# Performance work log

Hardware: AMD Instinct MI355X
Metric: run time of the kernel (lower is better)

Reference implementation:

```python
import jax
import jax.numpy as jnp
from jax import lax
import numpy as np

D_MODEL = 1024
BATCH = 16
SEQ = 2048
DEPTH = 2

CTX_LEN = 256
GRID_W = 64
HEAD_DIM = 64

NA_HEADS = 6
NA_WIN_ROWS = 8
NA_WIN_COLS = 16

GLA_HEADS = 4
GLA_DK = 32
GLA_DV = 64
GLA_RANK = 16
GLA_GATE_NORM = 16.0
GLA_CHUNK = 64

GQA_Q_HEADS = 6
GQA_KV_HEADS = 2
GQA_REP = GQA_Q_HEADS // GQA_KV_HEADS
Q_BLOCK = 128
ROPE_THETA = 10000.0
ROPE_AXIS_PAIRS = HEAD_DIM // 4

FFN_HIDDEN = ((8 * D_MODEL + 3 * 256 - 1) // (3 * 256)) * 256

NA_W = NA_HEADS * HEAD_DIM
GLA_KW = GLA_HEADS * GLA_DK
GLA_VW = GLA_HEADS * GLA_DV
GQA_QW = GQA_Q_HEADS * HEAD_DIM
GQA_KVW = GQA_KV_HEADS * HEAD_DIM
MIX_W = NA_W + GLA_VW + GQA_QW
IN_WIDTHS = (NA_W, NA_W, NA_W, GLA_KW, GLA_KW, GLA_VW, GLA_VW, 2 * GLA_RANK, GQA_QW, GQA_KVW, GQA_KVW)
IN_COLS = sum(IN_WIDTHS)
IN_SPLITS = [int(s) for s in np.cumsum(IN_WIDTHS)[:-1]]

DEEPNORM_ALPHA = (2.0 * DEPTH) ** 0.25
DEEPNORM_BETA = (8.0 * DEPTH) ** -0.25
LN_EPS = 1e-5
RMS_EPS = 1e-6


def layer_norm(x, g, b):
    xf = x.astype(jnp.float32)
    mu = jnp.mean(xf, axis=-1, keepdims=True)
    var = jnp.mean(jnp.square(xf - mu), axis=-1, keepdims=True)
    return ((xf - mu) * lax.rsqrt(var + LN_EPS) * g + b).astype(x.dtype)


def rms_norm(x, w):
    xf = x.astype(jnp.float32)
    ms = jnp.mean(jnp.square(xf), axis=-1, keepdims=True)
    return (xf * lax.rsqrt(ms + RMS_EPS) * w).astype(x.dtype)


def modulate(x, shift, scale):
    return x * (1 + scale) + shift


def to_heads(t, n_heads):
    b, n, _ = t.shape
    return t.reshape(b, n, n_heads, -1).transpose(0, 2, 1, 3)


def merge_heads(t):
    b, h, n, d = t.shape
    return t.transpose(0, 2, 1, 3).reshape(b, n, h * d)


def flip_seq(t):
    return jnp.flip(t, axis=2)


def axial_rope_tables(n_tokens):
    t = jnp.arange(n_tokens)
    row = (t // GRID_W).astype(jnp.float32)
    col = (t % GRID_W).astype(jnp.float32)
    inv_freq = ROPE_THETA ** (-jnp.arange(ROPE_AXIS_PAIRS, dtype=jnp.float32) / ROPE_AXIS_PAIRS)
    ang_r = row[:, None] * inv_freq
    ang_c = col[:, None] * inv_freq
    ang = jnp.concatenate([ang_r, ang_r, ang_c, ang_c], axis=-1)
    return jnp.cos(ang), jnp.sin(ang)


def apply_axial_rope(x, cos, sin):
    xf = x.astype(jnp.float32)
    x1, x2, x3, x4 = jnp.split(xf, 4, axis=-1)
    rot = jnp.concatenate([-x2, x1, -x4, x3], axis=-1)
    return (xf * cos + rot * sin).astype(x.dtype)


def context_attention(q, k, v):
    s = jnp.einsum('bgrqd,bgkd->bgrqk', q, k, preferred_element_type=jnp.float32) * (q.shape[-1] ** -0.5)
    p = jax.nn.softmax(s, axis=-1).astype(v.dtype)
    return jnp.einsum('bgrqk,bgkd->bgrqd', p, v)


def neighborhood_attention(q, k, v, k_ctx, v_ctx, rpb):
    B, H, N, d = q.shape
    rows = N // GRID_W
    wr = min(NA_WIN_ROWS, rows)
    scale = d ** -0.5
    qg = q.reshape(B, H, rows, GRID_W, d)
    kg = k.reshape(B, H, rows, GRID_W, d)
    vg = v.reshape(B, H, rows, GRID_W, d)
    cols = jnp.arange(GRID_W)
    col_start = jnp.clip(cols - NA_WIN_COLS // 2, 0, GRID_W - NA_WIN_COLS)
    col_in = (cols[None, :] >= col_start[:, None]) & (cols[None, :] < col_start[:, None] + NA_WIN_COLS)
    dc_idx = jnp.clip(cols[None, :] - cols[:, None], -(NA_WIN_COLS - 1), NA_WIN_COLS - 1) + (NA_WIN_COLS - 1)

    def row_block(r):
        rs = jnp.clip(r - wr // 2, 0, rows - wr)
        q_r = lax.dynamic_index_in_dim(qg, r, axis=2, keepdims=False)
        k_s = lax.dynamic_slice_in_dim(kg, rs, wr, axis=2)
        v_s = lax.dynamic_slice_in_dim(vg, rs, wr, axis=2)
        dr_idx = rs + jnp.arange(wr) - r + (NA_WIN_ROWS - 1)
        bias = rpb[:, dr_idx[None, :, None], dc_idx[:, None, :]]
        s_lat = jnp.einsum('bhqd,bhrkd->bhqrk', q_r, k_s, preferred_element_type=jnp.float32) * scale + bias.astype(jnp.float32)
        s_lat = jnp.where(col_in[:, None, :], s_lat, -jnp.inf).reshape(B, H, GRID_W, wr * GRID_W)
        s_ctx = jnp.einsum('bhqd,bhcd->bhqc', q_r, k_ctx, preferred_element_type=jnp.float32) * scale
        p = jax.nn.softmax(jnp.concatenate([s_lat, s_ctx], axis=-1), axis=-1).astype(v.dtype)
        p_lat = p[..., : wr * GRID_W].reshape(B, H, GRID_W, wr, GRID_W)
        p_ctx = p[..., wr * GRID_W:]
        return jnp.einsum('bhqrk,bhrkd->bhqd', p_lat, v_s) + jnp.einsum('bhqc,bhcd->bhqd', p_ctx, v_ctx)

    o = lax.map(row_block, jnp.arange(rows))
    return o.transpose(1, 2, 0, 3, 4).reshape(B, H, N, d)


def gqa_latent_attention(q, k, v, k_ctx, v_ctx):
    B, G, R, N, d = q.shape
    nb = N // Q_BLOCK
    keys = jnp.concatenate([k, k_ctx], axis=2)
    vals = jnp.concatenate([v, v_ctx], axis=2)
    qb = q.reshape(B, G, R, nb, Q_BLOCK, d).transpose(3, 0, 1, 2, 4, 5)

    def block(q_blk):
        s = jnp.einsum('bgrqd,bgkd->bgrqk', q_blk, keys, preferred_element_type=jnp.float32) * (d ** -0.5)
        p = jax.nn.softmax(s, axis=-1).astype(vals.dtype)
        return jnp.einsum('bgrqk,bgkd->bgrqd', p, vals)

    o = lax.map(block, qb)
    return o.transpose(1, 2, 3, 0, 4, 5).reshape(B, G * R, N, d)


def gla_log_gates(lr, wa2, ba):
    B, N, _ = lr.shape
    z = jnp.einsum('bner,erk->ebnk', lr.reshape(B, N, 2, GLA_RANK), wa2) + ba[:, None, None, :]
    la = jax.nn.log_sigmoid(z.astype(jnp.float32)) / GLA_GATE_NORM
    la = la.reshape(2, B, N, GLA_HEADS, GLA_DK).transpose(0, 1, 3, 2, 4)
    return la[0], la[1]


def gla_chunked(q, k, v, log_a, s0):
    B, H, N, dk = q.shape
    dv = v.shape[-1]
    nc = N // GLA_CHUNK

    def to_chunks(t):
        return t.astype(jnp.float32).reshape(B, H, nc, GLA_CHUNK, t.shape[-1]).transpose(2, 0, 1, 3, 4)

    causal = jnp.tril(jnp.ones((GLA_CHUNK, GLA_CHUNK), dtype=bool))

    def step(S, xs):
        qi, ki, vi, gi = xs
        b = jnp.cumsum(gi, axis=-2)
        b_last = b[..., -1:, :]
        diff = b[..., :, None, :] - b[..., None, :, :]
        decay = jnp.exp(jnp.where(causal[:, :, None], diff, -jnp.inf))
        A = jnp.einsum('bhtd,bhsd,bhtsd->bhts', qi, ki, decay)
        o = jnp.einsum('bhts,bhsv->bhtv', A, vi) + jnp.einsum('bhtd,bhdv->bhtv', qi * jnp.exp(b), S)
        S = jnp.exp(b_last)[..., 0, :, None] * S + jnp.einsum('bhsd,bhsv->bhdv', ki * jnp.exp(b_last - b), vi)
        return S, o

    S, o = lax.scan(step, s0.astype(jnp.float32), (to_chunks(q), to_chunks(k), to_chunks(v), to_chunks(log_a)))
    return o.transpose(1, 2, 0, 3, 4).reshape(B, H, N, dv).astype(v.dtype), S


def gla_final_state(k, v, log_a):
    b = jnp.cumsum(log_a.astype(jnp.float32), axis=2)
    w = jnp.exp(b[:, :, -1:, :] - b)
    return jnp.einsum('bhsd,bhsv->bhdv', k.astype(jnp.float32) * w, v.astype(jnp.float32))


def gla_bidirectional(q, k, v, la_f, la_b, s_f, s_b):
    o_f, s_f_end = gla_chunked(q, k, v, la_f, s_f)
    o_b, s_b_end = gla_chunked(flip_seq(q), flip_seq(k), flip_seq(v), flip_seq(la_b), s_b)
    return o_f + flip_seq(o_b), s_f_end, s_b_end


def gla_output(o, norm_w, g):
    return merge_heads(rms_norm(o, norm_w)) * jax.nn.silu(g)


def token_mixers(u, uc, w_in, rpb, gla_wa2, gla_ba, gla_norm_w, q_norm_w, k_norm_w, rope_cos, rope_sin, ctx_out):
    B, N, _ = u.shape
    (na_q, na_k, na_v, gl_q, gl_k, gl_v, gl_g, gl_lr, ga_q, ga_k, ga_v) = jnp.split(u @ w_in, IN_SPLITS, axis=-1)
    (na_qc, na_kc, na_vc, gl_qc, gl_kc, gl_vc, gl_gc, gl_lrc, ga_qc, ga_kc, ga_vc) = jnp.split(uc @ w_in, IN_SPLITS, axis=-1)

    k_na_c = to_heads(na_kc, NA_HEADS)
    v_na_c = to_heads(na_vc, NA_HEADS)
    o_na = neighborhood_attention(to_heads(na_q, NA_HEADS), to_heads(na_k, NA_HEADS), to_heads(na_v, NA_HEADS), k_na_c, v_na_c, rpb)

    la_f, la_b = gla_log_gates(gl_lr, gla_wa2, gla_ba)
    la_fc, la_bc = gla_log_gates(gl_lrc, gla_wa2, gla_ba)
    k_gl_c = to_heads(gl_kc, GLA_HEADS)
    v_gl_c = to_heads(gl_vc, GLA_HEADS)
    if ctx_out:
        s0 = jnp.zeros((B, GLA_HEADS, GLA_DK, GLA_DV), jnp.float32)
        q_gl_c = to_heads(gl_qc, GLA_HEADS) * GLA_DK ** -0.5
        oc_gl, s_f, s_b = gla_bidirectional(q_gl_c, k_gl_c, v_gl_c, la_fc, la_bc, s0, s0)
    else:
        s_f = gla_final_state(k_gl_c, v_gl_c, la_fc)
        s_b = gla_final_state(flip_seq(k_gl_c), flip_seq(v_gl_c), flip_seq(la_bc))
    o_gl, _, _ = gla_bidirectional(to_heads(gl_q, GLA_HEADS) * GLA_DK ** -0.5, to_heads(gl_k, GLA_HEADS), to_heads(gl_v, GLA_HEADS), la_f, la_b, s_f, s_b)

    q_ga = apply_axial_rope(rms_norm(to_heads(ga_q, GQA_Q_HEADS), q_norm_w), rope_cos, rope_sin)
    k_ga = apply_axial_rope(rms_norm(to_heads(ga_k, GQA_KV_HEADS), k_norm_w), rope_cos, rope_sin)
    k_ga_c = rms_norm(to_heads(ga_kc, GQA_KV_HEADS), k_norm_w)
    v_ga_c = to_heads(ga_vc, GQA_KV_HEADS)
    o_ga = gqa_latent_attention(q_ga.reshape(B, GQA_KV_HEADS, GQA_REP, N, HEAD_DIM), k_ga, to_heads(ga_v, GQA_KV_HEADS), k_ga_c, v_ga_c)

    o = jnp.concatenate([merge_heads(o_na), gla_output(o_gl, gla_norm_w, gl_g), merge_heads(o_ga)], axis=-1)
    if not ctx_out:
        return o, None

    L = uc.shape[1]
    oc_na = context_attention(to_heads(na_qc, NA_HEADS)[:, :, None], k_na_c, v_na_c)[:, :, 0]
    q_ga_c = rms_norm(to_heads(ga_qc, GQA_Q_HEADS), q_norm_w).reshape(B, GQA_KV_HEADS, GQA_REP, L, HEAD_DIM)
    oc_ga = context_attention(q_ga_c, k_ga_c, v_ga_c).reshape(B, GQA_Q_HEADS, L, HEAD_DIM)
    oc = jnp.concatenate([merge_heads(oc_na), gla_output(oc_gl, gla_norm_w, gl_gc), merge_heads(oc_ga)], axis=-1)
    return o, oc


def swiglu(u, w_ffn_in, w_ffn_out):
    a, b = jnp.split(u @ w_ffn_in, 2, axis=-1)
    return (jax.nn.silu(a) * b) @ w_ffn_out


# ... rest of the reference not shown
```

## Files before the change

kernel.hip:

```cpp
#include <hip/hip_runtime.h>
#include <hip/hip_cooperative_groups.h>
#include <cstdio>
#include <cstdint>
namespace cg = cooperative_groups;

#ifndef PM
#define PM 0x1ff
#endif
#ifndef GV
#define GV 0
#endif
#ifndef DUP
#define DUP 0
#endif
#ifndef ONE_LAUNCH
#define ONE_LAUNCH 1
#endif

typedef unsigned short bf16_t;
typedef short bf16x8 __attribute__((ext_vector_type(8)));
typedef short s16x4 __attribute__((ext_vector_type(4)));
typedef float f32x4 __attribute__((ext_vector_type(4)));
typedef float f32x2 __attribute__((ext_vector_type(2)));
typedef unsigned u32x4 __attribute__((ext_vector_type(4)));
typedef unsigned u32x2 __attribute__((ext_vector_type(2)));
#define DI __device__ __forceinline__

constexpr int NB = 16, NSEQ = 2048, LC = 256, DM = 1024;
constexpr int NLAT = NB * NSEQ;
constexpr int NCTX = NB * LC;
constexpr int NROWS = NLAT + NCTX;
constexpr int PC = 2592;
constexpr int NPAD_IN = 2688;
constexpr int FH = 2816;
constexpr int C_NAQ = 0, C_NAK = 384, C_NAV = 768, C_GLQ = 1152, C_GLK = 1280, C_GLV = 1408, C_GLG = 1664,
              C_GAQ = 1920, C_GAK = 2304, C_GAV = 2432, C_GLR = 2560;
constexpr float ALPHA = 1.41421356237f;
constexpr float LOG2E = 1.44269504089f;
constexpr float QSCALE = 0.125f * LOG2E;

constexpr size_t al256(size_t x) { return (x + 255) & ~(size_t)255; }
constexpr size_t OFF_WTIN = 0;
constexpr size_t OFF_WTOUT = OFF_WTIN + al256((size_t)2 * NPAD_IN * 1024 * 2);
constexpr size_t OFF_WTFI = OFF_WTOUT + al256((size_t)2 * 1024 * 1024 * 2);
constexpr size_t OFF_WTFO = OFF_WTFI + al256((size_t)2 * 5632 * 1024 * 2);
constexpr size_t OFF_MOD = OFF_WTFO + al256((size_t)2 * 1024 * FH * 2);
constexpr size_t OFF_TAB = OFF_MOD + al256((size_t)2 * 17 * 6144 * 4);
constexpr size_t OFF_ROPE = OFF_TAB + al256((size_t)2 * 4 * 17 * 1024 * 4);
constexpr size_t OFF_ST1 = OFF_ROPE + al256((size_t)2 * 64 * 16 * 4);
constexpr size_t OFF_ST2 = OFF_ST1 + al256((size_t)NROWS * 16 * 4);
constexpr size_t OFF_LS = OFF_ST2 + al256((size_t)NROWS * 16 * 4);
constexpr size_t OFF_BL = OFF_LS + al256((size_t)NB * 4 * 2 * 36 * 2048 * 4);
constexpr size_t OFF_CTXY2 = OFF_BL + al256((size_t)NB * 4 * 2 * 36 * 32 * 4);
constexpr size_t OFF_UF = OFF_LS;
constexpr size_t OFF_Y1 = OFF_UF + al256((size_t)NROWS * 1024 * 2);
constexpr size_t OFF_P = OFF_Y1 + al256((size_t)NROWS * 1024 * 4);
constexpr size_t OFF_BAR = OFF_P + al256((size_t)NROWS * FH * 2);
constexpr size_t BAR_BYTES = 16384;
constexpr size_t WS_END = OFF_BAR + BAR_BYTES;

constexpr int SMEM_BYTES = 73728 + 6144;
constexpr int NPHASE = 20;

struct Params {
  const float *x, *c, *ctx, *c_ctx, *w_ada, *b_ada, *w_in, *na_rpb, *gla_wa2, *gla_ba, *gla_norm_w, *qnorm_w, *knorm_w,
      *w_out, *ln1_g, *ln1_b, *w_ffn_in, *w_ffn_out, *ln2_g, *ln2_b;
  float* out;
  char* ws;
  int ph_lo, ph_hi;
  int wave_id, pad_;
};

DI unsigned pack2(float lo, float hi) {
  unsigned r;
  asm("v_cvt_pk_bf16_f32 %0, %1, %2" : "=v"(r) : "v"(lo), "v"(hi));
  return r;
}
DI bf16_t f2bf(float f) { return (bf16_t)(pack2(f, 0.f) & 0xffffu); }
DI float bf2f(unsigned h) { return __uint_as_float(h << 16); }
DI float bflo(unsigned u) { return __uint_as_float(u << 16); }
DI float bfhi(unsigned u) { return __uint_as_float(u & 0xffff0000u); }
DI f32x4 mfma16(bf16x8 a, bf16x8 b, f32x4 c) { return __builtin_amdgcn_mfma_f32_16x16x32_bf16(a, b, c, 0, 0, 0); }
DI float siluf(float x) { return x / (1.f + __expf(-x)); }
DI int tidx(const Params& p) {
  int t = (p.wave_id << 6) | (int)__builtin_amdgcn_mbcnt_hi(~0u, __builtin_amdgcn_mbcnt_lo(~0u, 0u));
  asm volatile("" : "+v"(t));
  return t;
}
DI float shx(float v, int m) { return __shfl_xor(v, m, 64); }

DI int dest_row(int kind, int n) {
  if (kind == 0) return n < 1920 ? n : (n < 1952 ? n + 640 : n - 32);
  if (kind == 2) { int q = n / FH, hd = n - q * FH; return (hd >> 6) * 128 + ((hd >> 5) & 1) * 64 + q * 32 + (hd & 31); }
  return n;
}

DI void wt_tile(const Params& p, const float* __restrict__ src, int K, int N, int kt, int nt, bf16_t* __restrict__ dst, int dstStride, int kind, char* smem) {
  float* tile = (float*)smem;
  const int tid = tidx(p), k0 = kt * 64, n0 = nt * 64;
#pragma unroll 4
  for (int ii = 0; ii < 16; ++ii) {
    int i = (tid >> 6) + 4 * ii, j = tid & 63, n = n0 + j;
    tile[i * 65 + j] = (n < N) ? src[(size_t)(k0 + i) * N + n] : 0.f;
  }
  __syncthreads();
#pragma unroll 4
  for (int ii = 0; ii < 16; ++ii) {
    int jj = (tid >> 6) + 4 * ii, kk = tid & 63, n = n0 + jj;
    if (n < N) dst[((size_t)((k0 + kk) >> 5) * dstStride + dest_row(kind, n)) * 32 + ((k0 + kk) & 31)] = f2bf(tile[kk * 65 + jj]);
  }
}

DI void mod_item(const Params& p, int l, int cgi, char* smem) {
  float* sc = (float*)smem;
  float* red = sc + 17 * 256;
  const int tid = tidx(p), col = tid & 31, kg = tid >> 5, n = cgi * 32 + col;
  float acc[17];
#pragma unroll
  for (int r = 0; r < 17; ++r) acc[r] = 0.f;
  const float* w = p.w_ada + (size_t)l * 1024 * 6144 + n;
  for (int kc = 0; kc < 4; ++kc) {
    __syncthreads();
#pragma unroll
    for (int r = 0; r < 17; ++r) {
      float v = (r < 16) ? p.c[r * 1024 + kc * 256 + tid] : p.c_ctx[kc * 256 + tid];
      sc[r * 256 + tid] = siluf(v);
    }
    __syncthreads();
#pragma unroll 4
    for (int kk = 0; kk < 32; ++kk) {
      int kl = kg * 32 + kk;
      float wv = w[(size_t)(kc * 256 + kl) * 6144];
#pragma unroll
      for (int r = 0; r < 17; ++r) acc[r] += sc[r * 256 + kl] * wv;
    }
  }
#pragma unroll
  for (int r = 0; r < 17; ++r) red[(kg * 17 + r) * 32 + col] = acc[r];
  __syncthreads();
  float* MOD = (float*)(p.ws + OFF_MOD);
  for (int o = tid; o < 17 * 32; o += 256) {
    int r = o >> 5, cc = o & 31;
    float s = p.b_ada[l * 6144 + cgi * 32 + cc];
#pragma unroll
    for (int g = 0; g < 8; ++g) s += red[(g * 17 + r) * 32 + cc];
    MOD[((size_t)l * 17 + r) * 6144 + cgi * 32 + cc] = s;
  }
}

DI void phase_prepA(const Params& p, char* smem) {
  const int tid = tidx(p);
  for (int it = blockIdx.x; it < 6435; it += gridDim.x) {
    __syncthreads();
    if (it < 6048) {
      int l = it / 3024, r = it % 3024;
      if (r < 656) wt_tile(p, p.w_in + (size_t)l * 1024 * 2592, 1024, 2592, r / 41, r % 41, (bf16_t*)(p.ws + OFF_WTIN) + (size_t)l * NPAD_IN * 1024, NPAD_IN, 0, smem);
      else if (r < 912) { r -= 656; wt_tile(p, p.w_out + (size_t)l * 1024 * 1024, 1024, 1024, r / 16, r % 16, (bf16_t*)(p.ws + OFF_WTOUT) + (size_t)l * 1024 * 1024, 1024, 1, smem); }
      else if (r < 2320) { r -= 912; wt_tile(p, p.w_ffn_in + (size_t)l * 1024 * 5632, 1024, 5632, r / 88, r % 88, (bf16_t*)(p.ws + OFF_WTFI) + (size_t)l * 5632 * 1024, 5632, 2, smem); }
      else { r -= 2320; wt_tile(p, p.w_ffn_out + (size_t)l * FH * 1024, FH, 1024, r / 16, r % 16, (bf16_t*)(p.ws + OFF_WTFO) + (size_t)l * 1024 * FH, 1024, 1, smem); }
// ... 63 lines not shown
  bf16_t* P = (bf16_t*)(p.ws + OFF_P);
  const float* MOD = (const float*)(p.ws + OFF_MOD) + ((size_t)l * 17 + bidx) * 6144;

  const bf16_t* absrc; int astride;
  if (MODE == 0) { absrc = (const bf16_t*)(p.ws + OFF_Y1) + (size_t)row0 * 32; astride = 32; }
  else if (MODE == 1) { absrc = P + (size_t)row0 * PC; astride = PC; }
  else if (MODE == 2) { absrc = (const bf16_t*)(p.ws + OFF_UF) + (size_t)row0 * 32; astride = 32; }
  else { absrc = P + (size_t)row0 * 32; astride = 32; }
  constexpr int NPADB = (MODE == 0) ? NPAD_IN : (MODE == 2 ? 5632 : 1024);
  const bf16_t* wt;
  if (MODE == 0) wt = (const bf16_t*)(p.ws + OFF_WTIN) + (size_t)l * NPAD_IN * 1024;
  else if (MODE == 1) wt = (const bf16_t*)(p.ws + OFF_WTOUT) + (size_t)l * 1024 * 1024;
  else if (MODE == 2) wt = (const bf16_t*)(p.ws + OFF_WTFI) + (size_t)l * 5632 * 1024;
  else wt = (const bf16_t*)(p.ws + OFF_WTFO) + (size_t)l * 1024 * FH;
  const int prow = lane >> 2, pch = (lane & 3) ^ ((-(prow >> 2)) & 3);
  const unsigned aoff = (unsigned)(((wid * 64 + prow) * astride + pch * 8) * 2);
  const unsigned apiece = (unsigned)(16 * astride * 2);
  const unsigned boff = (unsigned)(((tn * 128 + wid * 32 + prow) * 32 + pch * 8) * 2);
  const char* abase0 = (const char*)absrc;
  const char* bbase0 = (const char*)wt;
  char* adst_t = As + wid * 4096 + lane * 16;
  char* bdst_t = Bs + wid * 2048 + lane * 16;
  auto dma_a = [&](int kt, int buf, int i) __attribute__((always_inline)) {
    size_t kk;
    if (MODE == 1) { kk = kt * 64; if (kk >= 768) kk += 2560; }
    else kk = (size_t)kt * NROWS * 64;
    const char* ub = abase0 + kk;
    __builtin_amdgcn_global_load_lds((const unsigned*)(ub + (aoff + (unsigned)i * apiece)), (unsigned*)(adst_t + buf * 24576 + i * 1024), 16, 0, 0);
  };
  auto dma_b = [&](int kt, int buf, int i) __attribute__((always_inline)) {
    const char* ub = bbase0 + (size_t)kt * NPADB * 64;
    __builtin_amdgcn_global_load_lds((const unsigned*)(ub + (boff + (unsigned)i * 1024u)), (unsigned*)(bdst_t + buf * 24576 + i * 1024), 16, 0, 0);
  };
  auto dma = [&](int kt, int buf) __attribute__((always_inline)) {
#pragma unroll
    for (int i = 0; i < 4; ++i) dma_a(kt, buf, i);
#pragma unroll
    for (int i = 0; i < 2; ++i) dma_b(kt, buf, i);
  };
  const int fpos = (fq ^ ((-(fr >> 2)) & 3)) * 16;

  f32x4 acc[8][4];
#pragma unroll
  for (int m = 0; m < 8; ++m)
#pragma unroll
    for (int n = 0; n < 4; ++n) acc[m][n] = (f32x4){0.f, 0.f, 0.f, 0.f};

  __syncthreads();
  dma(0, 0);
  dma(1, 1);
  dma(2, 2);
  asm volatile("s_waitcnt vmcnt(12)" ::: "memory");
  __syncthreads();
  bf16x8 af[8], bfc[4], bfn[4];
  {
    const char* ab = As + (wr * 128 + fr) * 64 + fpos;
    const char* bb = Bs + (wc * 64 + fr) * 64 + fpos;
#pragma unroll
    for (int n = 0; n < 4; ++n) bfc[n] = *(const bf16x8*)(bb + n * 1024);
#pragma unroll
    for (int m = 0; m < 4; ++m) af[m] = *(const bf16x8*)(ab + m * 1024);
#pragma unroll
    for (int n = 0; n < 4; ++n) bfn[n] = bfc[n];
    __builtin_amdgcn_s_waitcnt(0xC07F);
  }
  int sc = 0;
#pragma unroll 1
  for (int kt = 0; kt < NK; ++kt) {
    const int sn = (sc == 2) ? 0 : sc + 1;
    {
      const char* ab = As + sc * 24576 + (wr * 128 + fr) * 64 + fpos;
#pragma unroll
      for (int m = 4; m < 8; ++m) af[m] = *(const bf16x8*)(ab + m * 1024);
    }
    __builtin_amdgcn_sched_barrier(0);
#pragma unroll
    for (int m = 0; m < 4; ++m)
#pragma unroll
      for (int n = 0; n < 4; ++n) { if (VAR != 2 && VAR != 3) acc[m][n] = mfma16(bfc[n], af[m], acc[m][n]); else asm volatile("" :: "v"(bfc[n]), "v"(af[m])); }
    __builtin_amdgcn_sched_barrier(0);
    if (kt + 2 < NK) asm volatile("s_waitcnt vmcnt(6) lgkmcnt(0)" ::: "memory");
    else asm volatile("s_waitcnt vmcnt(0) lgkmcnt(0)" ::: "memory");
    __syncthreads();
    if (VAR != 1 && VAR != 3 && kt + 3 < NK) dma(kt + 3, sc);
    if (kt + 1 < NK) {
      const char* ab = As + sn * 24576 + (wr * 128 + fr) * 64 + fpos;
      const char* bb = Bs + sn * 24576 + (wc * 64 + fr) * 64 + fpos;
#pragma unroll
      for (int n = 0; n < 4; ++n) bfn[n] = *(const bf16x8*)(bb + n * 1024);
#pragma unroll
      for (int m = 0; m < 4; ++m) af[m] = *(const bf16x8*)(ab + m * 1024);
    }
    __builtin_amdgcn_sched_barrier(0);
#pragma unroll
    for (int m = 4; m < 8; ++m)
#pragma unroll
      for (int n = 0; n < 4; ++n) { if (VAR != 2 && VAR != 3) acc[m][n] = mfma16(bfc[n], af[m], acc[m][n]); else asm volatile("" :: "v"(bfc[n]), "v"(af[m])); }
    __builtin_amdgcn_sched_barrier(0);
#pragma unroll
    for (int n = 0; n < 4; ++n) bfc[n] = bfn[n];
    sc = sn;
    __builtin_amdgcn_s_waitcnt(0xC07F);
  }
  int fr_e = fr;
  asm volatile("" : "+v"(fr_e));
  if (MODE == 0) {
    const int hs = tn * 2 + wc;
    if (hs > 40) return;
    const bool isq = (hs >= 30 && hs < 36), isk = (hs == 36 || hs == 37);
    if (isq || isk) {
      const float* nw = (isq ? p.qnorm_w : p.knorm_w) + l * 64;
      const float* rc = (const float*)(p.ws + OFF_ROPE);
      float w_[4][4];
#pragma unroll
      for (int n = 0; n < 4; ++n)
#pragma unroll
        for (int j = 0; j < 4; ++j) w_[n][j] = nw[n * 16 + fq * 4 + j];
#pragma unroll
      for (int m = 0; m < 8; ++m) {
        float ss = 0.f;
#pragma unroll
        for (int n = 0; n < 4; ++n)
#pragma unroll
          for (int j = 0; j < 4; ++j) ss += acc[m][n][j] * acc[m][n][j];
        ss += shx(ss, 16); ss += shx(ss, 32);
        float inv = rsqrtf(ss * (1.f / 64.f) + 1e-6f);
#pragma unroll
        for (int n = 0; n < 4; ++n)
#pragma unroll
          for (int j = 0; j < 4; ++j) acc[m][n][j] *= inv * w_[n][j];
        if (lat) {
          int t = (row0 + wr * 128 + m * 16 + fr_e) & (NSEQ - 1);
          int gr = t >> 6, gc = t & 63;
#pragma unroll
          for (int j = 0; j < 4; ++j) {
            float cr = rc[gr * 16 + fq * 4 + j], sr = rc[1024 + gr * 16 + fq * 4 + j];
            float cc = rc[gc * 16 + fq * 4 + j], sn = rc[1024 + gc * 16 + fq * 4 + j];
            float x1 = acc[m][0][j], x2 = acc[m][1][j], x3 = acc[m][2][j], x4 = acc[m][3][j];
            acc[m][0][j] = x1 * cr - x2 * sr; acc[m][1][j] = x2 * cr + x1 * sr;
            acc[m][2][j] = x3 * cc - x4 * sn; acc[m][3][j] = x4 * cc + x3 * sn;
          }
        }
      }
    }
    float scl = 1.f;
    if (hs < 6 || isq) scl = QSCALE;
    else if (hs == 18 || hs == 19) scl = 0.17677669529663687f;
    const int nmax = (hs == 40) ? 2 : 4;
#pragma unroll
    for (int m = 0; m < 8; ++m) {
      bf16_t* pr = P + (size_t)(row0 + wr * 128 + m * 16 + fr_e) * PC + hs * 64 + fq * 4;
#pragma unroll
      for (int n = 0; n < 4; ++n) {
        if (n < nmax) {
          u32x2 u; u.x = pack2(acc[m][n][0] * scl, acc[m][n][1] * scl); u.y = pack2(acc[m][n][2] * scl, acc[m][n][3] * scl);
          *(u32x2*)(pr + n * 16) = u;
        }
      }
    }
  } else if (MODE == 2) {
    bf16_t* H = P;
#pragma unroll
    for (int m = 0; m < 8; ++m) {
      bf16_t* hr = H + ((size_t)(tn * 2 + wc) * NROWS + row0 + wr * 128 + m * 16 + fr_e) * 32 + fq * 4;
#pragma unroll
      for (int n = 0; n < 2; ++n) {
        float h0 = siluf(acc[m][n][0]) * acc[m][n + 2][0], h1 = siluf(acc[m][n][1]) * acc[m][n + 2][1];
        float h2 = siluf(acc[m][n][2]) * acc[m][n + 2][2], h3 = siluf(acc[m][n][3]) * acc[m][n + 2][3];
        u32x2 u; u.x = pack2(h0, h1); u.y = pack2(h2, h3);
        *(u32x2*)(hr + n * 16) = u;
      }
    }
  } else {
    const float* gate = MOD + (MODE == 1 ? 2048 : 5120) + tn * 128 + wc * 64 + fq * 4;
    const float* lng = nullptr; const float* lnb = nullptr; const float* xs; const float* st = nullptr;
    float* dst; float* stout;
    bool doln;
    if (MODE == 1) {
      doln = (l == 1);
      if (l == 0) xs = lat ? p.x + (size_t)row0 * 1024 : p.ctx + (size_t)(row0 - NLAT) * 1024;
      else { xs = p.out + (size_t)row0 * 1024; st = ST2 + (size_t)row0 * 16; lng = p.ln2_g; lnb = p.ln2_b; }
      dst = Y1 + (size_t)row0 * 1024;
      stout = (float*)(p.ws + OFF_ST1) + (size_t)row0 * 16;
    } else {
      doln = true;
      xs = Y1 + (size_t)row0 * 1024; st = ST1 + (size_t)row0 * 16; lng = p.ln1_g + l * 1024; lnb = p.ln1_b + l * 1024;
      dst = lat ? p.out + (size_t)row0 * 1024 : CTXY2 + (size_t)(row0 - NLAT) * 1024;
      stout = (float*)(p.ws + OFF_ST2) + (size_t)row0 * 16;
    }
    const int cb = tn * 128 + wc * 64 + fq * 4;
    float* rst = red + 1024;
    if (doln) { float m_, r_; row_stats(st + (size_t)tid * 16, m_, r_); rst[tid * 2] = m_; rst[tid * 2 + 1] = r_; }
    __syncthreads();
#pragma unroll
    for (int m = 0; m < 8; ++m) {
      const int rl = wr * 128 + m * 16 + fr_e;
      float rmu = 0.f, rrs = 1.f;
      if (doln) { rmu = rst[rl * 2]; rrs = rst[rl * 2 + 1]; }
      float s_ = 0.f, ss = 0.f;
      const float* xr = xs + (size_t)rl * 1024 + cb;
      float* dr = dst + (size_t)rl * 1024 + cb;
#pragma unroll
      for (int n = 0; n < 4; ++n) {
        const f32x4 gv = *(const f32x4*)(gate + n * 16);
        f32x4 xv = *(const f32x4*)(xr + n * 16);
        if (doln) {
          const f32x4 lg = *(const f32x4*)(lng + cb + n * 16), lb = *(const f32x4*)(lnb + cb + n * 16);
          xv.x = (xv.x - rmu) * rrs * lg.x + lb.x; xv.y = (xv.y - rmu) * rrs * lg.y + lb.y;
          xv.z = (xv.z - rmu) * rrs * lg.z + lb.z; xv.w = (xv.w - rmu) * rrs * lg.w + lb.w;
        }
        f32x4 o;
        o.x = ALPHA * xv.x + gv.x * acc[m][n][0]; o.y = ALPHA * xv.y + gv.y * acc[m][n][1];
        o.z = ALPHA * xv.z + gv.z * acc[m][n][2]; o.w = ALPHA * xv.w + gv.w * acc[m][n][3];
        *(f32x4*)(dr + n * 16) = o;
        s_ += o.x + o.y + o.z + o.w;
        ss += o.x * o.x + o.y * o.y + o.z * o.z + o.w * o.w;
      }
      s_ += shx(s_, 16); s_ += shx(s_, 32);
      ss += shx(ss, 16); ss += shx(ss, 32);
      if (fq == 0) { red[((wr * 2 + wc) * 128 + m * 16 + fr_e) * 2] = s_; red[((wr * 2 + wc) * 128 + m * 16 + fr_e) * 2 + 1] = ss; }
      if (m & 1) __builtin_amdgcn_sched_barrier(0);
    }
    __syncthreads();
    {
      int r = tid, w_ = r >> 7, rr = r & 127;
      float s = red[((w_ * 2 + 0) * 128 + rr) * 2] + red[((w_ * 2 + 1) * 128 + rr) * 2];
      float ss = red[((w_ * 2 + 0) * 128 + rr) * 2 + 1] + red[((w_ * 2 + 1) * 128 + rr) * 2 + 1];
      *(f32x2*)(stout + (size_t)r * 16 + tn * 2) = (f32x2){s, ss};
    }
  }
}

template <int MODE, int VAR = 0>
DI void phase_gemm(const Params& p, int l, char* smem) {
  const int NT = (MODE == 0) ? 21 : (MODE == 2 ? 44 : 8);
  const int MT = (l == 0 || MODE == 0) ? 144 : 128;
  const int vb = (blockIdx.x & 7) * (gridDim.x >> 3) + (blockIdx.x >> 3);
  for (int t = vb; t < MT * NT; t += gridDim.x) {
    const int g = t / (8 * NT), r = t - g * 8 * NT;
    gemm_tile<MODE, VAR>(p, l, g * 8 + (r & 7), r >> 3, smem);
  }
}

typedef __attribute__((address_space(3))) s16x4 lds_s16x4;
template <int NH>
DI void attn_item(const Params& p, int qrow0, int qcol, int kcol, int vcol, int lat_row0, int nb_lat, int ctx_row0, int nb_ctx,
                  bool na, int dr0, const float* rpb_h, char* smem, bool dry = false) {
  bf16_t* KV = (bf16_t*)smem;
  float* rpbs = (float*)(KV + 4 * 64 * 72);
  const int tid = tidx(p), lane = tid & 63, w = tid >> 6, fr = lane & 15, fq = lane >> 4;
  bf16_t* P = (bf16_t*)(p.ws + OFF_P);
  __syncthreads();
  if (na) for (int i = tid; i < 465; i += 256) rpbs[i] = rpb_h[i] * LOG2E;
  bf16x8 qf[NH][2];
  f32x4 o[NH][4];
  float mrun[NH], lrun[NH];
#pragma unroll
  for (int hh = 0; hh < NH; ++hh) {
    const bf16_t* qp = P + (size_t)(qrow0 + w * 16 + fr) * PC + qcol + hh * 64 + fq * 8;
    qf[hh][0] = *(const bf16x8*)qp; qf[hh][1] = *(const bf16x8*)(qp + 32);
#pragma unroll
    for (int i = 0; i < 4; ++i) o[hh][i] = (f32x4){0.f, 0.f, 0.f, 0.f};
    mrun[hh] = -1e30f; lrun[hh] = 0.f;
  }
  const int nb = nb_lat + nb_ctx;
  u32x4 rk[2], rv[2];
  const int lkey = tid >> 3, ldc = (tid & 7) * 8;
  auto gload = [&](int kb) __attribute__((always_inline)) {
    int rb = kb < nb_lat ? lat_row0 + kb * 64 : ctx_row0 + (kb - nb_lat) * 64;
#pragma unroll
    for (int i = 0; i < 2; ++i) {
      const bf16_t* rp = P + (size_t)(rb + lkey + i * 32) * PC + ldc;
      rk[i] = *(const u32x4*)(rp + kcol);
      rv[i] = *(const u32x4*)(rp + vcol);
    }
  };
  auto lstore = [&](int buf) __attribute__((always_inline)) {
#pragma unroll
    for (int i = 0; i < 2; ++i) {
      bf16_t* d = KV + buf * 2 * 64 * 72 + (lkey + i * 32) * 72 + ldc;
      *(u32x4*)d = rk[i];
      *(u32x4*)(d + 64 * 72) = rv[i];
    }
  };
  const int qj = w * 16 + fr;
  const int cs = min(max(qj - 8, 0), 48);
  gload(0);
  lstore(0);
  __syncthreads();
  for (int kb = 0; kb < nb; ++kb) {
    const bf16_t* Kb = KV + (kb & 1) * 2 * 64 * 72;
    const bf16_t* Vb = Kb + 64 * 72;
    if (kb + 1 < nb) gload(kb + 1);
    const bool msk = na && kb < nb_lat;
    int mt_lo = 0, mt_hi = 3;
    if (msk) { mt_lo = (w >= 2) ? w - 1 : 0; mt_hi = (w <= 1) ? w + 1 : 3; }
    bf16x8 kf[4][2];
#pragma unroll
    for (int mt = 0; mt < 4; ++mt)
      if (mt >= mt_lo && mt <= mt_hi) {
        kf[mt][0] = *(const bf16x8*)(Kb + (mt * 16 + fr) * 72 + fq * 8);
        kf[mt][1] = *(const bf16x8*)(Kb + (mt * 16 + fr) * 72 + 32 + fq * 8);
      }
    bf16x8 pf[NH][2];
#pragma unroll
    for (int hh = 0; hh < NH; ++hh) {
      f32x4 s[4];
#pragma unroll
      for (int mt = 0; mt < 4; ++mt) {
        if (mt >= mt_lo && mt <= mt_hi) {
          s[mt] = mfma16(kf[mt][0], qf[hh][0], (f32x4){0.f, 0.f, 0.f, 0.f});
          s[mt] = mfma16(kf[mt][1], qf[hh][1], s[mt]);
          if (msk) {
#pragma unroll
            for (int j = 0; j < 4; ++j) {
              int kc = mt * 16 + fq * 4 + j;
              bool valid = (kc >= cs) && (kc < cs + 16);
              int bi = min(max(kc - qj, -15), 15);
              s[mt][j] = valid ? s[mt][j] + rpbs[(dr0 + kb) * 31 + bi + 15] : -1e30f;
            }
          }
        } else s[mt] = (f32x4){-1e30f, -1e30f, -1e30f, -1e30f};
      }
      float mx = fmaxf(fmaxf(fmaxf(s[0][0], s[0][1]), fmaxf(s[0][2], s[0][3])), fmaxf(fmaxf(s[1][0], s[1][1]), fmaxf(s[1][2], s[1][3])));
      mx = fmaxf(mx, fmaxf(fmaxf(fmaxf(s[2][0], s[2][1]), fmaxf(s[2][2], s[2][3])), fmaxf(fmaxf(s[3][0], s[3][1]), fmaxf(s[3][2], s[3][3]))));
      mx = fmaxf(mx, shx(mx, 16)); mx = fmaxf(mx, shx(mx, 32));
      const float mnew = fmaxf(mrun[hh], mx);
      if (__builtin_amdgcn_ballot_w64(mnew > mrun[hh]) != 0) {
        const float alpha = __builtin_amdgcn_exp2f(mrun[hh] - mnew);
        mrun[hh] = mnew;
        lrun[hh] *= alpha;
#pragma unroll
        for (int i = 0; i < 4; ++i) { o[hh][i][0] *= alpha; o[hh][i][1] *= alpha; o[hh][i][2] *= alpha; o[hh][i][3] *= alpha; }
      }
      float ps = 0.f;
#pragma unroll
      for (int mt = 0; mt < 4; ++mt)
#pragma unroll
        for (int j = 0; j < 4; ++j) { float e = __builtin_amdgcn_exp2f(s[mt][j] - mnew); s[mt][j] = e; ps += e; }
      lrun[hh] += ps;
#pragma unroll
      for (int kp = 0; kp < 2; ++kp) {
        u32x4 pk;
        pk.x = pack2(s[2 * kp][0], s[2 * kp][1]); pk.y = pack2(s[2 * kp][2], s[2 * kp][3]);
        pk.z = pack2(s[2 * kp + 1][0], s[2 * kp + 1][1]); pk.w = pack2(s[2 * kp + 1][2], s[2 * kp + 1][3]);
        pf[hh][kp] = __builtin_bit_cast(bf16x8, pk);
      }
    }
#pragma unroll
    for (int kp = 0; kp < 2; ++kp) {
      if ((kp == 0 && mt_lo <= 1) || (kp == 1 && mt_hi >= 2)) {
#pragma unroll
        for (int dt = 0; dt < 4; ++dt) {
          const bf16_t* vp = Vb + (kp * 32 + fq * 4 + (fr >> 2)) * 72 + dt * 16 + (fr & 3) * 4;
          s16x4 lo = __builtin_amdgcn_ds_read_tr16_b64_v4i16((lds_s16x4*)vp);
          s16x4 hi = __builtin_amdgcn_ds_read_tr16_b64_v4i16((lds_s16x4*)(vp + 16 * 72));
          bf16x8 vf = __builtin_shufflevector(lo, hi, 0, 1, 2, 3, 4, 5, 6, 7);
#pragma unroll
          for (int hh = 0; hh < NH; ++hh) o[hh][dt] = mfma16(vf, pf[hh][kp], o[hh][dt]);
        }
      }
    }
    if (kb + 1 < nb) lstore((kb + 1) & 1);
    __syncthreads();
  }
#pragma unroll
  for (int hh = 0; hh < NH; ++hh) {
    float lt = lrun[hh];
    lt += shx(lt, 16); lt += shx(lt, 32);
    const float inv = 1.f / lt;
    bf16_t* op = dry ? (bf16_t*)(p.ws + OFF_Y1) + (size_t)((qrow0 + w * 16 + fr) & 16383) * PC + qcol + hh * 64 + fq * 4
                     : P + (size_t)(qrow0 + w * 16 + fr) * PC + qcol + hh * 64 + fq * 4;
#pragma unroll
    for (int dt = 0; dt < 4; ++dt) {
      u32x2 u; u.x = pack2(o[hh][dt][0] * inv, o[hh][dt][1] * inv); u.y = pack2(o[hh][dt][2] * inv, o[hh][dt][3] * inv);
      *(u32x2*)(op + dt * 16) = u;
    }
  }
}

DI float logsig(float z) { return fminf(z, 0.f) - __logf(1.f + __expf(-fabsf(z))); }
DI int chunk_row0(int b, int cidx) { return cidx < 4 ? NLAT + b * LC + cidx * 64 : b * NSEQ + (cidx - 4) * 64; }
DI int chain_pos(int cidx, int dir) { return dir == 0 ? cidx : (cidx < 4 ? 3 - cidx : 39 - cidx); }

DI void gla_gates(const Params& p, int l, int h, int dir, int row0, float* bs, float* lrs, float* was, float* segt) {
  const int tid = tidx(p);
  const bf16_t* P = (const bf16_t*)(p.ws + OFF_P);
  {
    int s = tid >> 2, r4 = (tid & 3) * 4;
    u32x2 u = *(const u32x2*)(P + (size_t)(row0 + s) * PC + C_GLR + dir * 16 + r4);
    lrs[s * 17 + r4] = bflo(u.x); lrs[s * 17 + r4 + 1] = bfhi(u.x); lrs[s * 17 + r4 + 2] = bflo(u.y); lrs[s * 17 + r4 + 3] = bfhi(u.y);
    for (int i = tid; i < 512; i += 256) was[i] = p.gla_wa2[(((size_t)l * 2 + dir) * 16 + (i >> 5)) * 128 + h * 32 + (i & 31)];
  }
  __syncthreads();
  const int d = tid & 31, sg = tid >> 5;
  const float ba = p.gla_ba[(l * 2 + dir) * 128 + h * 32 + d];
  float la[8];
#pragma unroll
  for (int i = 0; i < 8; ++i) {
    int s = sg * 8 + i;
    float z = ba;
#pragma unroll
    for (int r = 0; r < 16; ++r) z += lrs[s * 17 + r] * was[r * 32 + d];
    la[i] = logsig(z) * (1.f / 16.f);
  }
  if (dir == 0) {
#pragma unroll
    for (int i = 1; i < 8; ++i) la[i] += la[i - 1];
    segt[sg * 32 + d] = la[7];
  } else {
#pragma unroll
    for (int i = 6; i >= 0; --i) la[i] += la[i + 1];
    segt[sg * 32 + d] = la[0];
  }
  __syncthreads();
  float pre = 0.f;
#pragma unroll
  for (int g = 0; g < 8; ++g) {
    float v = segt[g * 32 + d];
    if (dir == 0 ? (g < sg) : (g > sg)) pre += v;
  }
#pragma unroll
  for (int i = 0; i < 8; ++i) bs[(sg * 8 + i) * 33 + d] = la[i] + pre;
  __syncthreads();
}

DI void gla_passA(const Params& p, int l, int item, char* smem) {
  float* bs = (float*)smem;
  float* kw = bs + 64 * 33;
  float* vs = kw + 64 * 32;
  float* lrs = vs + 64 * 64;
  float* was = lrs + 64 * 17;
  float* segt = was + 512;
  const int tid = tidx(p);
  int dir = item & 1, cidx = (item >> 1) % 36, bh = item / 72, h = bh & 3, b = bh >> 2;
  const int row0 = chunk_row0(b, cidx);
  const bf16_t* P = (const bf16_t*)(p.ws + OFF_P);
  __syncthreads();
  gla_gates(p, l, h, dir, row0, bs, lrs, was, segt);
  {
    int s = tid >> 2, d8 = (tid & 3) * 8;
    u32x4 u = *(const u32x4*)(P + (size_t)(row0 + s) * PC + C_GLK + h * 32 + d8);
    unsigned uu[4] = {u.x, u.y, u.z, u.w};
    const int slast = dir == 0 ? 63 : 0;
#pragma unroll
    for (int e = 0; e < 4; ++e) {
      int d0 = d8 + 2 * e;
      kw[s * 32 + d0] = bflo(uu[e]) * __expf(bs[slast * 33 + d0] - bs[s * 33 + d0]);
      kw[s * 32 + d0 + 1] = bfhi(uu[e]) * __expf(bs[slast * 33 + d0 + 1] - bs[s * 33 + d0 + 1]);
    }
    int v16 = (tid & 3) * 16;
#pragma unroll
    for (int q = 0; q < 2; ++q) {
// ... 391 lines not shown
```

Baseline: 3.846 ms.

## Async global-to-LDS triple-buffered K/V loads in attention, MFMA row sums

The attention kernel now uses global_load_lds DMA with an XOR-swizzled LDS layout and a three-stage buffer ring that prefetches two blocks ahead, replacing register-staged loads and padded stores. Softmax row sums are computed with an MFMA against a ones vector instead of cross-lane shuffles, the conditional rescale branch is removed, and QK score computation is batched across heads before the masking pass. Separately, the GEMM main loop reorders the second MFMA half ahead of the next-stage LDS reads and issues the DMA after them, and pack2 uses a compiler bf16 conversion instead of inline asm. The aim is to hide K/V load latency and cut VALU and shuffle work, at the cost of more LDS, higher register pressure from batched scores, and more complex swizzle addressing.

```diff
diff --git a/kernel.hip b/kernel.hip
--- a/kernel.hip
+++ b/kernel.hip
@@ -71,10 +71,10 @@
   int wave_id, pad_;
 };
 
+typedef __bf16 bf16x2_t __attribute__((ext_vector_type(2)));
 DI unsigned pack2(float lo, float hi) {
-  unsigned r;
-  asm("v_cvt_pk_bf16_f32 %0, %1, %2" : "=v"(r) : "v"(lo), "v"(hi));
-  return r;
+  bf16x2_t v = {(__bf16)lo, (__bf16)hi};
+  return __builtin_bit_cast(unsigned, v);
 }
 DI bf16_t f2bf(float f) { return (bf16_t)(pack2(f, 0.f) & 0xffffu); }
 DI float bf2f(unsigned h) { return __uint_as_float(h << 16); }
@@ -304,7 +304,11 @@
     if (kt + 2 < NK) asm volatile("s_waitcnt vmcnt(6) lgkmcnt(0)" ::: "memory");
     else asm volatile("s_waitcnt vmcnt(0) lgkmcnt(0)" ::: "memory");
     __syncthreads();
-    if (VAR != 1 && VAR != 3 && kt + 3 < NK) dma(kt + 3, sc);
+#pragma unroll
+    for (int m = 4; m < 8; ++m)
+#pragma unroll
+      for (int n = 0; n < 4; ++n) { if (VAR != 2 && VAR != 3) acc[m][n] = mfma16(bfc[n], af[m], acc[m][n]); else asm volatile("" :: "v"(bfc[n]), "v"(af[m])); }
+    __builtin_amdgcn_sched_barrier(0);
     if (kt + 1 < NK) {
       const char* ab = As + sn * 24576 + (wr * 128 + fr) * 64 + fpos;
       const char* bb = Bs + sn * 24576 + (wc * 64 + fr) * 64 + fpos;
@@ -314,10 +318,7 @@
       for (int m = 0; m < 4; ++m) af[m] = *(const bf16x8*)(ab + m * 1024);
     }
     __builtin_amdgcn_sched_barrier(0);
-#pragma unroll
-    for (int m = 4; m < 8; ++m)
-#pragma unroll
-      for (int n = 0; n < 4; ++n) { if (VAR != 2 && VAR != 3) acc[m][n] = mfma16(bfc[n], af[m], acc[m][n]); else asm volatile("" :: "v"(bfc[n]), "v"(af[m])); }
+    if (VAR != 1 && VAR != 3 && kt + 3 < NK) dma(kt + 3, sc);
     __builtin_amdgcn_sched_barrier(0);
 #pragma unroll
     for (int n = 0; n < 4; ++n) bfc[n] = bfn[n];
@@ -468,52 +469,52 @@
 template <int NH>
 DI void attn_item(const Params& p, int qrow0, int qcol, int kcol, int vcol, int lat_row0, int nb_lat, int ctx_row0, int nb_ctx,
                   bool na, int dr0, const float* rpb_h, char* smem, bool dry = false) {
-  bf16_t* KV = (bf16_t*)smem;
-  float* rpbs = (float*)(KV + 4 * 64 * 72);
+  char* KV = smem;
+  float* rpbs = (float*)(smem + 3 * 16384);
   const int tid = tidx(p), lane = tid & 63, w = tid >> 6, fr = lane & 15, fq = lane >> 4;
   bf16_t* P = (bf16_t*)(p.ws + OFF_P);
   __syncthreads();
   if (na) for (int i = tid; i < 465; i += 256) rpbs[i] = rpb_h[i] * LOG2E;
   bf16x8 qf[NH][2];
-  f32x4 o[NH][4];
-  float mrun[NH], lrun[NH];
+  f32x4 o[NH][4], lsum[NH];
+  float mrun[NH];
+  const bf16x8 ones = (bf16x8){0x3F80, 0x3F80, 0x3F80, 0x3F80, 0x3F80, 0x3F80, 0x3F80, 0x3F80};
 #pragma unroll
   for (int hh = 0; hh < NH; ++hh) {
     const bf16_t* qp = P + (size_t)(qrow0 + w * 16 + fr) * PC + qcol + hh * 64 + fq * 8;
     qf[hh][0] = *(const bf16x8*)qp; qf[hh][1] = *(const bf16x8*)(qp + 32);
 #pragma unroll
     for (int i = 0; i < 4; ++i) o[hh][i] = (f32x4){0.f, 0.f, 0.f, 0.f};
-    mrun[hh] = -1e30f; lrun[hh] = 0.f;
+    mrun[hh] = -1e30f; lsum[hh] = (f32x4){0.f, 0.f, 0.f, 0.f};
   }
   const int nb = nb_lat + nb_ctx;
-  u32x4 rk[2], rv[2];
-  const int lkey = tid >> 3, ldc = (tid & 7) * 8;
-  auto gload = [&](int kb) __attribute__((always_inline)) {
-    int rb = kb < nb_lat ? lat_row0 + kb * 64 : ctx_row0 + (kb - nb_lat) * 64;
+  const unsigned goff = (unsigned)(((w * 16 + (lane >> 3)) * PC + (((lane & 7) ^ (lane >> 3)) * 8)) * 2);
+  char* dstk = KV + w * 2048 + lane * 16;
+  auto dma = [&](int kb, int st) __attribute__((always_inline)) {
+    const int rb = kb < nb_lat ? lat_row0 + kb * 64 : ctx_row0 + (kb - nb_lat) * 64;
+    const char* ub = (const char*)(P + (size_t)rb * PC);
 #pragma unroll
     for (int i = 0; i < 2; ++i) {
-      const bf16_t* rp = P + (size_t)(rb + lkey + i * 32) * PC + ldc;
-      rk[i] = *(const u32x4*)(rp + kcol);
-      rv[i] = *(const u32x4*)(rp + vcol);
-    }
-  };
-  auto lstore = [&](int buf) __attribute__((always_inline)) {
-#pragma unroll
-    for (int i = 0; i < 2; ++i) {
-      bf16_t* d = KV + buf * 2 * 64 * 72 + (lkey + i * 32) * 72 + ldc;
-      *(u32x4*)d = rk[i];
-      *(u32x4*)(d + 64 * 72) = rv[i];
+      __builtin_amdgcn_global_load_lds((const unsigned*)(ub + kcol * 2 + (goff + (unsigned)(i * 8 * PC * 2))), (unsigned*)(dstk + st * 16384 + i * 1024), 16, 0, 0);
+      __builtin_amdgcn_global_load_lds((const unsigned*)(ub + vcol * 2 + (goff + (unsigned)(i * 8 * PC * 2))), (unsigned*)(dstk + st * 16384 + 8192 + i * 1024), 16, 0, 0);
     }
   };
   const int qj = w * 16 + fr;
   const int cs = min(max(qj - 8, 0), 48);
-  gload(0);
-  lstore(0);
-  __syncthreads();
+  const int koff = fr * 128;
+  const int kx0 = ((fq) ^ (fr & 7)) * 16, kx1 = ((4 + fq) ^ (fr & 7)) * 16;
+  const int vr7 = ((fq & 1) * 4 + (fr >> 2));
+  const int voff = (fq * 4 + (fr >> 2)) * 128 + (fr & 1) * 8;
+  dma(0, 0);
+  if (nb > 1) dma(1, 1);
+  if (nb > 1) asm volatile("s_waitcnt vmcnt(4)" ::: "memory"); else asm volatile("s_waitcnt vmcnt(0)" ::: "memory");
+  __syncthreads();
+  int sc = 0;
   for (int kb = 0; kb < nb; ++kb) {
-    const bf16_t* Kb = KV + (kb & 1) * 2 * 64 * 72;
-    const bf16_t* Vb = Kb + 64 * 72;
-    if (kb + 1 < nb) gload(kb + 1);
+    const char* Kb = KV + sc * 16384;
+    const char* Vb = Kb + 8192;
+    const int sn2 = (sc == 0) ? 2 : sc - 1;
+    if (kb + 2 < nb) dma(kb + 2, sn2);
     const bool msk = na && kb < nb_lat;
     int mt_lo = 0, mt_hi = 3;
     if (msk) { mt_lo = (w >= 2) ? w - 1 : 0; mt_hi = (w <= 1) ? w + 1 : 3; }
@@ -521,51 +522,58 @@
 #pragma unroll
     for (int mt = 0; mt < 4; ++mt)
       if (mt >= mt_lo && mt <= mt_hi) {
-        kf[mt][0] = *(const bf16x8*)(Kb + (mt * 16 + fr) * 72 + fq * 8);
-        kf[mt][1] = *(const bf16x8*)(Kb + (mt * 16 + fr) * 72 + 32 + fq * 8);
+        kf[mt][0] = *(const bf16x8*)(Kb + koff + mt * 2048 + kx0);
+        kf[mt][1] = *(const bf16x8*)(Kb + koff + mt * 2048 + kx1);
       }
     bf16x8 pf[NH][2];
-#pragma unroll
-    for (int hh = 0; hh < NH; ++hh) {
-      f32x4 s[4];
+    f32x4 s[NH][4];
+#pragma unroll
+    for (int hh = 0; hh < NH; ++hh)
 #pragma unroll
       for (int mt = 0; mt < 4; ++mt) {
         if (mt >= mt_lo && mt <= mt_hi) {
-          s[mt] = mfma16(kf[mt][0], qf[hh][0], (f32x4){0.f, 0.f, 0.f, 0.f});
-          s[mt] = mfma16(kf[mt][1], qf[hh][1], s[mt]);
-          if (msk) {
+          s[hh][mt] = mfma16(kf[mt][0], qf[hh][0], (f32x4){0.f, 0.f, 0.f, 0.f});
+          s[hh][mt] = mfma16(kf[mt][1], qf[hh][1], s[hh][mt]);
+        } else s[hh][mt] = (f32x4){-1e30f, -1e30f, -1e30f, -1e30f};
+      }
+    if (msk) {
+#pragma unroll
+      for (int hh = 0; hh < NH; ++hh)
+#pragma unroll
+        for (int mt = 0; mt < 4; ++mt)
+          if (mt >= mt_lo && mt <= mt_hi) {
 #pragma unroll
             for (int j = 0; j < 4; ++j) {
               int kc = mt * 16 + fq * 4 + j;
               bool valid = (kc >= cs) && (kc < cs + 16);
               int bi = min(max(kc - qj, -15), 15);
-              s[mt][j] = valid ? s[mt][j] + rpbs[(dr0 + kb) * 31 + bi + 15] : -1e30f;
+              s[hh][mt][j] = valid ? s[hh][mt][j] + rpbs[(dr0 + kb) * 31 + bi + 15] : -1e30f;
             }
           }
-        } else s[mt] = (f32x4){-1e30f, -1e30f, -1e30f, -1e30f};
-      }
-      float mx = fmaxf(fmaxf(fmaxf(s[0][0], s[0][1]), fmaxf(s[0][2], s[0][3])), fmaxf(fmaxf(s[1][0], s[1][1]), fmaxf(s[1][2], s[1][3])));
-      mx = fmaxf(mx, fmaxf(fmaxf(fmaxf(s[2][0], s[2][1]), fmaxf(s[2][2], s[2][3])), fmaxf(fmaxf(s[3][0], s[3][1]), fmaxf(s[3][2], s[3][3]))));
+    }
+#pragma unroll
+    for (int hh = 0; hh < NH; ++hh) {
+      float mx = fmaxf(fmaxf(fmaxf(s[hh][0][0], s[hh][0][1]), fmaxf(s[hh][0][2], s[hh][0][3])), fmaxf(fmaxf(s[hh][1][0], s[hh][1][1]), fmaxf(s[hh][1][2], s[hh][1][3])));
+      mx = fmaxf(mx, fmaxf(fmaxf(fmaxf(s[hh][2][0], s[hh][2][1]), fmaxf(s[hh][2][2], s[hh][2][3])), fmaxf(fmaxf(s[hh][3][0], s[hh][3][1]), fmaxf(s[hh][3][2], s[hh][3][3]))));
       mx = fmaxf(mx, shx(mx, 16)); mx = fmaxf(mx, shx(mx, 32));
       const float mnew = fmaxf(mrun[hh], mx);
-      if (__builtin_amdgcn_ballot_w64(mnew > mrun[hh]) != 0) {
-        const float alpha = __builtin_amdgcn_exp2f(mrun[hh] - mnew);
-        mrun[hh] = mnew;
-        lrun[hh] *= alpha;
-#pragma unroll
-        for (int i = 0; i < 4; ++i) { o[hh][i][0] *= alpha; o[hh][i][1] *= alpha; o[hh][i][2] *= alpha; o[hh][i][3] *= alpha; }
-      }
-      float ps = 0.f;
-#pragma unroll
-      for (int mt = 0; mt < 4; ++mt)
-#pragma unroll
-        for (int j = 0; j < 4; ++j) { float e = __builtin_amdgcn_exp2f(s[mt][j] - mnew); s[mt][j] = e; ps += e; }
-      lrun[hh] += ps;
+      const float alpha = __builtin_amdgcn_exp2f(mrun[hh] - mnew);
+      mrun[hh] = mnew;
+      const f32x4 av = (f32x4){alpha, alpha, alpha, alpha}, mv = (f32x4){mnew, mnew, mnew, mnew};
+      lsum[hh] = lsum[hh] * av;
+#pragma unroll
+      for (int i = 0; i < 4; ++i) o[hh][i] = o[hh][i] * av;
+#pragma unroll
+      for (int mt = 0; mt < 4; ++mt) {
+        f32x4 d = s[hh][mt] - mv;
+        d[0] = __builtin_amdgcn_exp2f(d[0]); d[1] = __builtin_amdgcn_exp2f(d[1]); d[2] = __builtin_amdgcn_exp2f(d[2]); d[3] = __builtin_amdgcn_exp2f(d[3]);
+        s[hh][mt] = d;
+      }
 #pragma unroll
       for (int kp = 0; kp < 2; ++kp) {
         u32x4 pk;
-        pk.x = pack2(s[2 * kp][0], s[2 * kp][1]); pk.y = pack2(s[2 * kp][2], s[2 * kp][3]);
-        pk.z = pack2(s[2 * kp + 1][0], s[2 * kp + 1][1]); pk.w = pack2(s[2 * kp + 1][2], s[2 * kp + 1][3]);
+        pk.x = pack2(s[hh][2 * kp][0], s[hh][2 * kp][1]); pk.y = pack2(s[hh][2 * kp][2], s[hh][2 * kp][3]);
+        pk.z = pack2(s[hh][2 * kp + 1][0], s[hh][2 * kp + 1][1]); pk.w = pack2(s[hh][2 * kp + 1][2], s[hh][2 * kp + 1][3]);
         pf[hh][kp] = __builtin_bit_cast(bf16x8, pk);
       }
     }
@@ -573,24 +581,40 @@
     for (int kp = 0; kp < 2; ++kp) {
       if ((kp == 0 && mt_lo <= 1) || (kp == 1 && mt_hi >= 2)) {
 #pragma unroll
+        for (int hh = 0; hh < NH; ++hh) lsum[hh] = mfma16(ones, pf[hh][kp], lsum[hh]);
+        s16x4 vl[4], vh[4];
+        {
+          const unsigned a0 = (unsigned)(size_t)(Vb + voff + kp * 4096 + (((0 + ((fr & 3) >> 1)) ^ vr7) * 16));
+          const unsigned a1 = (unsigned)(size_t)(Vb + voff + kp * 4096 + (((2 + ((fr & 3) >> 1)) ^ vr7) * 16));
+          const unsigned a2 = (unsigned)(size_t)(Vb + voff + kp * 4096 + (((4 + ((fr & 3) >> 1)) ^ vr7) * 16));
+          const unsigned a3 = (unsigned)(size_t)(Vb + voff + kp * 4096 + (((6 + ((fr & 3) >> 1)) ^ vr7) * 16));
+          asm volatile(
+              "ds_read_b64_tr_b16 %0, %8\n\tds_read_b64_tr_b16 %1, %8 offset:2048\n\t"
+              "ds_read_b64_tr_b16 %2, %9\n\tds_read_b64_tr_b16 %3, %9 offset:2048\n\t"
+              "ds_read_b64_tr_b16 %4, %10\n\tds_read_b64_tr_b16 %5, %10 offset:2048\n\t"
+              "ds_read_b64_tr_b16 %6, %11\n\tds_read_b64_tr_b16 %7, %11 offset:2048\n\t"
+              "s_waitcnt lgkmcnt(0)"
+              : "=&v"(vl[0]), "=&v"(vh[0]), "=&v"(vl[1]), "=&v"(vh[1]), "=&v"(vl[2]), "=&v"(vh[2]), "=&v"(vl[3]), "=&v"(vh[3])
+              : "v"(a0), "v"(a1), "v"(a2), "v"(a3)
+              : "memory");
+        }
+#pragma unroll
         for (int dt = 0; dt < 4; ++dt) {
-          const bf16_t* vp = Vb + (kp * 32 + fq * 4 + (fr >> 2)) * 72 + dt * 16 + (fr & 3) * 4;
-          s16x4 lo = __builtin_amdgcn_ds_read_tr16_b64_v4i16((lds_s16x4*)vp);
-          s16x4 hi = __builtin_amdgcn_ds_read_tr16_b64_v4i16((lds_s16x4*)(vp + 16 * 72));
-          bf16x8 vf = __builtin_shufflevector(lo, hi, 0, 1, 2, 3, 4, 5, 6, 7);
+          bf16x8 vf = __builtin_shufflevector(vl[dt], vh[dt], 0, 1, 2, 3, 4, 5, 6, 7);
 #pragma unroll
           for (int hh = 0; hh < NH; ++hh) o[hh][dt] = mfma16(vf, pf[hh][kp], o[hh][dt]);
         }
       }
     }
-    if (kb + 1 < nb) lstore((kb + 1) & 1);
-    __syncthreads();
+    if (kb + 2 < nb) asm volatile("s_waitcnt vmcnt(4) lgkmcnt(0)" ::: "memory");
+    else asm volatile("s_waitcnt vmcnt(0) lgkmcnt(0)" ::: "memory");
+    __builtin_amdgcn_s_barrier();
+    asm volatile("" ::: "memory");
+    sc = (sc == 2) ? 0 : sc + 1;
   }
 #pragma unroll
   for (int hh = 0; hh < NH; ++hh) {
-    float lt = lrun[hh];
-    lt += shx(lt, 16); lt += shx(lt, 32);
-    const float inv = 1.f / lt;
+    const float inv = 1.f / lsum[hh][0];
     bf16_t* op = dry ? (bf16_t*)(p.ws + OFF_Y1) + (size_t)((qrow0 + w * 16 + fr) & 16383) * PC + qcol + hh * 64 + fq * 4
                      : P + (size_t)(qrow0 + w * 16 + fr) * PC + qcol + hh * 64 + fq * 4;
 #pragma unroll
```

Result: no change. 3.787 ms (-1.5%).
